# Kernel optimization log

Measured on AMD Instinct MI355X. Metric: run time of the kernel, lower is better.

The kernel has to match this reference:

```python
import jax, jax.numpy as jnp
from jax import lax

D_MODEL = 1024
BATCH = 16
SEQ = 4096
DEPTH = 1
DEC_BATCH = 32
DEC_SEQ = 64
PAST_LEN = 4096

CHUNK = 64
Q_BLOCK = 128
HEAD_DIM = 64
N_HEADS_A = 8
N_KV_A = 2
N_IDX_HEADS = 8
IDX_DIM = 64
TOPK_MAX = 256
N_HEADS_B = 8
MIX_WIDTH = (N_HEADS_A + N_HEADS_B) * HEAD_DIM
ROT_DIM = HEAD_DIM // 4
ROPE_THETA = 500000.0
D_FF = 2816
LN_EPS = 1e-5
ALPHA = (2.0 * DEPTH) ** 0.25
BETA = (8.0 * DEPTH) ** -0.25
COL_SIZES = (N_HEADS_A * HEAD_DIM, N_KV_A * HEAD_DIM, N_KV_A * HEAD_DIM,
             N_IDX_HEADS * IDX_DIM, IDX_DIM, N_IDX_HEADS,
             N_HEADS_B * HEAD_DIM, N_HEADS_B * HEAD_DIM, N_HEADS_B * HEAD_DIM, N_HEADS_B)
N_IN = sum(COL_SIZES)


def layer_norm(x, g, b):
    xf = x.astype(jnp.float32)
    mu = jnp.mean(xf, axis=-1, keepdims=True)
    var = jnp.mean(jnp.square(xf - mu), axis=-1, keepdims=True)
    return ((xf - mu) * lax.rsqrt(var + LN_EPS) * g.astype(jnp.float32) + b.astype(jnp.float32)).astype(x.dtype)


def swiglu(x, w_gate, w_up, w_down):
    return (jax.nn.silu(x @ w_gate) * (x @ w_up)) @ w_down


def macaron_half(x, g, b, w_gate, w_up, w_down):
    return layer_norm(ALPHA * x + 0.5 * swiglu(x, w_gate, w_up, w_down), g, b)


def partial_rope(x, pos):
    half = ROT_DIM // 2
    inv_freq = ROPE_THETA ** (-jnp.arange(half, dtype=jnp.float32) * 2.0 / ROT_DIM)
    ang = pos.astype(jnp.float32)[:, None] * inv_freq[None, :]
    cos = jnp.cos(ang)[None, :, None, :].astype(x.dtype)
    sin = jnp.sin(ang)[None, :, None, :].astype(x.dtype)
    x1 = x[..., :half]
    x2 = x[..., half:ROT_DIM]
    return jnp.concatenate([x1 * cos - x2 * sin, x2 * cos + x1 * sin, x[..., ROT_DIM:]], axis=-1)


def project(h, pos, w_in, b_f):
    B, T = h.shape[0], h.shape[1]
    z = h @ w_in
    parts = []
    off = 0
    for s in COL_SIZES:
        parts.append(z[..., off:off + s])
        off += s
    q_a, k_a, v_a, q_i, k_i, w_i, q_b, k_b, v_b, f_b = parts
    q_a = partial_rope(q_a.reshape(B, T, N_HEADS_A, HEAD_DIM), pos)
    k_a = partial_rope(k_a.reshape(B, T, N_KV_A, HEAD_DIM), pos)
    v_a = v_a.reshape(B, T, N_KV_A, HEAD_DIM)
    q_i = partial_rope(q_i.reshape(B, T, N_IDX_HEADS, IDX_DIM), pos)
    k_i = partial_rope(k_i.reshape(B, T, 1, IDX_DIM), pos)[:, :, 0]
    w_i = w_i * (N_IDX_HEADS ** -0.5)
    q_b = q_b.reshape(B, T, N_HEADS_B, HEAD_DIM)
    k_b = k_b.reshape(B, T, N_HEADS_B, HEAD_DIM)
    v_b = v_b.reshape(B, T, N_HEADS_B, HEAD_DIM)
    logf_b = jax.nn.log_sigmoid((f_b + b_f).astype(jnp.float32))
    return q_a, k_a, v_a, q_i, k_i, w_i, q_b, k_b, v_b, logf_b


def dsa_block(q, qi, wi, qpos, k, v, ki, k_sel):
    B, Tq = q.shape[0], q.shape[1]
    S = k.shape[1]
    rel = jax.nn.relu(jnp.einsum('bthi,bsi->bths', qi, ki) * (IDX_DIM ** -0.5))
    score = jnp.einsum('bth,bths->bts', wi, rel).astype(jnp.float32)
    qchunk = qpos // CHUNK
    admissible = (jnp.arange(S, dtype=jnp.int32) // CHUNK)[None, :] <= qchunk[:, None]
    score = jnp.where(admissible[None], score, -jnp.inf)
    _, idx = lax.top_k(score, k_sel)
    valid = (idx // CHUNK) <= qchunk[None, :, None]
    kg = jax.vmap(lambda kk, ii: kk[ii])(k, idx)
    vg = jax.vmap(lambda vv, ii: vv[ii])(v, idx)
    qg = q.reshape(B, Tq, N_KV_A, N_HEADS_A // N_KV_A, HEAD_DIM)
    logits = jnp.einsum('bthgd,btnhd->bthgn', qg, kg).astype(jnp.float32) * (HEAD_DIM ** -0.5)
    logits = jnp.where(valid[:, :, None, None, :], logits, -jnp.inf)
    p = jax.nn.softmax(logits, axis=-1).astype(v.dtype)
    o = jnp.einsum('bthgn,btnhd->bthgd', p, vg)
    return o.reshape(B, Tq, N_HEADS_A * HEAD_DIM)


def fox_block(q, cq, qpos, k, v, ck_t):
    B, Tq = q.shape[0], q.shape[1]
    S = k.shape[1]
    logits = jnp.einsum('bthd,bshd->bhts', q, k).astype(jnp.float32) * (HEAD_DIM ** -0.5)
    bias = jnp.transpose(cq, (0, 2, 1))[..., :, None] - ck_t[..., None, :]
    causal = jnp.arange(S, dtype=jnp.int32)[None, :] <= qpos[:, None]
    logits = jnp.where(causal, logits + bias, -jnp.inf)
    p = jax.nn.softmax(logits, axis=-1).astype(v.dtype)
    o = jnp.einsum('bhts,bshd->bthd', p, v)
    return o.reshape(B, Tq, N_HEADS_B * HEAD_DIM)


def mixer_prompt(q_a, k_a, v_a, q_i, k_i, w_i, q_b, k_b, v_b, logf_b):
    B, T = q_a.shape[0], q_a.shape[1]
    nb = T // Q_BLOCK
    k_sel = min(TOPK_MAX, T // 4)
    pos = jnp.arange(T, dtype=jnp.int32)
    cum = jnp.cumsum(logf_b, axis=1)
    ck_t = jnp.transpose(cum, (0, 2, 1))

    def blocks(a):
        return jnp.moveaxis(a.reshape((B, nb, Q_BLOCK) + a.shape[2:]), 1, 0)

    def body(xs):
        qa, qi, wi, qb, cq, qpos = xs
        oa = dsa_block(qa, qi, wi, qpos, k_a, v_a, k_i, k_sel)
        ob = fox_block(qb, cq, qpos, k_b, v_b, ck_t)
        return jnp.concatenate([oa, ob], axis=-1)

    out = lax.map(body, (blocks(q_a), blocks(q_i), blocks(w_i), blocks(q_b), blocks(cum),
                         pos.reshape(nb, Q_BLOCK)))
    return jnp.moveaxis(out, 0, 1).reshape(B, T, MIX_WIDTH)


def mixer_sample(q_a, k_a, v_a, q_i, k_i, w_i, q_b, k_b, v_b, logf_b, pos,
                 c_k_a, c_v_a, c_kidx, c_k_b, c_v_b, c_logf):
    past = c_k_a.shape[1]
    ka_all = jnp.concatenate([c_k_a, k_a], axis=1)
    va_all = jnp.concatenate([c_v_a, v_a], axis=1)
    ki_all = jnp.concatenate([c_kidx, k_i], axis=1)
    kb_all = jnp.concatenate([c_k_b, k_b], axis=1)
    vb_all = jnp.concatenate([c_v_b, v_b], axis=1)
    L = ka_all.shape[1]
    k_sel = min(TOPK_MAX, L // 4)
    cum = jnp.cumsum(jnp.concatenate([c_logf.astype(jnp.float32), logf_b], axis=1), axis=1)
    oa = dsa_block(q_a, q_i, w_i, pos, ka_all, va_all, ki_all, k_sel)
    ob = fox_block(q_b, cum[:, past:], pos, kb_all, vb_all, jnp.transpose(cum, (0, 2, 1)))
    return jnp.concatenate([oa, ob], axis=-1)


def setup_inputs(seed: int = 0) -> dict:
    key = jax.random.key(seed)
    ks = jax.random.split(key, 24)
    f32 = jnp.float32
    nrm = lambda k, shape, scale: jax.random.normal(k, shape, f32) * scale
    cache_rows = (DEPTH, DEC_BATCH, PAST_LEN)
    return {
        "x_prompt": nrm(ks[0], (BATCH, SEQ, D_MODEL), 1.0),
        "x_sample": nrm(ks[1], (DEC_BATCH, DEC_SEQ, D_MODEL), 1.0),
        "cache_k_a": nrm(ks[2], cache_rows + (N_KV_A, HEAD_DIM), 1.0),
        "cache_v_a": nrm(ks[3], cache_rows + (N_KV_A, HEAD_DIM), 1.0),
        "cache_kidx_a": nrm(ks[4], cache_rows + (IDX_DIM,), 1.0),
        "cache_k_b": nrm(ks[5], cache_rows + (N_HEADS_B, HEAD_DIM), 1.0),
        "cache_v_b": nrm(ks[6], cache_rows + (N_HEADS_B, HEAD_DIM), 1.0),
        "cache_logf_b": jax.nn.log_sigmoid(jax.random.uniform(ks[7], cache_rows + (N_HEADS_B,), f32, 1.0, 5.0)
                                           + nrm(ks[8], cache_rows + (N_HEADS_B,), 1.0)),
        "w_in": nrm(ks[9], (DEPTH, D_MODEL, N_IN), D_MODEL ** -0.5),
        "b_f": jax.random.uniform(ks[10], (DEPTH, N_HEADS_B), f32, 1.0, 5.0),
        "w_out": nrm(ks[11], (DEPTH, MIX_WIDTH, D_MODEL), BETA * MIX_WIDTH ** -0.5),
        "ln1_g": 1.0 + nrm(ks[12], (DEPTH, D_MODEL), 0.05),
        "ln1_b": nrm(ks[13], (DEPTH, D_MODEL), 0.02),
        "ffn1_w_gate": nrm(ks[14], (DEPTH, D_MODEL, D_FF), D_MODEL ** -0.5),
        "ffn1_w_up": nrm(ks[15], (DEPTH, D_MODEL, D_FF), D_MODEL ** -0.5),
        "ffn1_w_down": nrm(ks[16], (DEPTH, D_FF, D_MODEL), BETA * D_FF ** -0.5),
        "ln2_g": 1.0 + nrm(ks[17], (DEPTH, D_MODEL), 0.05),
        "ln2_b": nrm(ks[18], (DEPTH, D_MODEL), 0.02),
        "ln3_g": 1.0 + nrm(ks[19], (DEPTH, D_MODEL), 0.05),
        "ln3_b": nrm(ks[20], (DEPTH, D_MODEL), 0.02),
        "ffn2_w_gate": nrm(ks[21], (DEPTH, D_MODEL, D_FF), D_MODEL ** -0.5),
        "ffn2_w_up": nrm(ks[22], (DEPTH, D_MODEL, D_FF), D_MODEL ** -0.5),
        "ffn2_w_down": nrm(ks[23], (DEPTH, D_FF, D_MODEL), BETA * D_FF ** -0.5),
    }


def reference(x_prompt, x_sample, cache_k_a, cache_v_a, cache_kidx_a, cache_k_b, cache_v_b, cache_logf_b,
              w_in, b_f, w_out, ln1_g, ln1_b, ffn1_w_gate, ffn1_w_up, ffn1_w_down,
              ln2_g, ln2_b, ln3_g, ln3_b, ffn2_w_gate, ffn2_w_up, ffn2_w_down):
    seq = x_prompt.shape[1]
    dec_seq = x_sample.shape[1]
    past = cache_k_a.shape[2]
    pos_p = jnp.arange(seq, dtype=jnp.int32)
    pos_s = past + jnp.arange(dec_seq, dtype=jnp.int32)
    xp = x_prompt
    xs = x_sample
    rows_p = []
    rows_s = []
    for l in range(DEPTH):
        hp = macaron_half(xp, ln1_g[l], ln1_b[l], ffn1_w_gate[l], ffn1_w_up[l], ffn1_w_down[l])
        qa, ka, va, qi, ki, wi, qb, kb, vb, lfb = project(hp, pos_p, w_in[l], b_f[l])
        mp = mixer_prompt(qa, ka, va, qi, ki, wi, qb, kb, vb, lfb)
        hp = layer_norm(ALPHA * hp + mp @ w_out[l], ln2_g[l], ln2_b[l])
        xp = macaron_half(hp, ln3_g[l], ln3_b[l], ffn2_w_gate[l], ffn2_w_up[l], ffn2_w_down[l])
        rows_p.append((ka, va, ki, kb, vb, lfb))
        hs = macaron_half(xs, ln1_g[l], ln1_b[l], ffn1_w_gate[l], ffn1_w_up[l], ffn1_w_down[l])
        qa, ka, va, qi, ki, wi, qb, kb, vb, lfb = project(hs, pos_s, w_in[l], b_f[l])
        ms = mixer_sample(qa, ka, va, qi, ki, wi, qb, kb, vb, lfb, pos_s,
                          cache_k_a[l], cache_v_a[l], cache_kidx_a[l], cache_k_b[l], cache_v_b[l], cache_logf_b[l])
        hs = layer_norm(ALPHA * hs + ms @ w_out[l], ln2_g[l], ln2_b[l])
        xs = macaron_half(hs, ln3_g[l], ln3_b[l], ffn2_w_gate[l], ffn2_w_up[l], ffn2_w_down[l])
        rows_s.append((ka, va, ki, kb, vb, lfb))
    new_k_a_p, new_v_a_p, new_kidx_p, new_k_b_p, new_v_b_p, new_logf_p = [jnp.stack(a, axis=0) for a in zip(*rows_p)]
    new_k_a_s, new_v_a_s, new_kidx_s, new_k_b_s, new_v_b_s, new_logf_s = [jnp.stack(a, axis=0) for a in zip(*rows_s)]
    y_prompt = xp
    y_sample = xs
    return (y_prompt, y_sample,
            new_k_a_p, new_v_a_p, new_kidx_p, new_k_b_p, new_v_b_p, new_logf_p,
            new_k_a_s, new_v_a_s, new_kidx_s, new_k_b_s, new_v_b_s, new_logf_s)
```

## Files before the change

### kernel.hip

```cpp
#include <hip/hip_runtime.h>
#include <hip/hip_cooperative_groups.h>
#include <cstdio>
#include <cstdint>
namespace cg = cooperative_groups;

constexpr int NP = 65536, NS = 2048, NTOK = NP + NS, DMODEL = 1024, DFF = 2816, NPROJ = 3072;
constexpr float ALPHA_RES = 1.189207115002721f;
constexpr float LNEPS = 1e-5f;
constexpr size_t O_YP = 0, O_YS = 67108864, O_KAP = 69206016, O_VAP = 77594624, O_KIP = 85983232, O_KBP = 90177536, O_VBP = 123731968,
                 O_LFP = 157286400, O_KAS = 157810688, O_VAS = 158072832, O_KIS = 158334976, O_KBS = 158466048, O_VBS = 159514624, O_LFS = 160563200;

namespace pg8 {
#define PG8_LAS __attribute__((address_space(3)))
typedef unsigned short bf16_t;
typedef short bf16x8 __attribute__((ext_vector_type(8)));
typedef float f32x4 __attribute__((ext_vector_type(4)));
typedef unsigned u32x4 __attribute__((ext_vector_type(4)));
constexpr int BM = 256, BK = 64, HALF = 128, HTB = HALF * BK * 2  , STAGE_BYTES = 8 * HTB, NXCD = 8, WGM = 8;

__host__ __device__ __forceinline__ int lds_byte(int r, int c) { const int st = (r >> 4) * 2 + (c >> 5), rr = r & 15, cc = c & 31, ob = rr * 64 + cc * 2; return st * 1024 + (ob ^ (((ob >> 9) & 1) << 5)); }
__host__ __device__ __forceinline__ void stage_rc(int b, int& R, int& C) { const int st = b / 1024, sb = b % 1024, swz = sb ^ (((sb >> 9) & 1) << 5); R = (st >> 1) * 16 + swz / 64; C = (st & 1) * 32 + (swz % 64) / 2; }
__host__ __device__ __forceinline__ int perm32(int rho) { const int n = rho >> 4, i = rho & 15; return 8 * (i >> 2) + 4 * n + (i & 3); }

struct Unit { int pm, pn; };
// ... 264 lines not shown
__device__ __forceinline__ int crow(int r, int hi) { return (r & 3) + 8 * (r >> 2) + 4 * hi; }
__device__ __forceinline__ s16x4 vtr(lds_cptr p) { typedef short v4i16_t __attribute__((ext_vector_type(4))); return __builtin_bit_cast(s16x4, __builtin_amdgcn_ds_read_tr16_b64_v4i16((LAS v4i16_t*)p)); }
__device__ __forceinline__ float xhalf_max(float m) { auto rr = __builtin_amdgcn_permlane32_swap(__float_as_uint(m), __float_as_uint(m), false, false); return fmaxf(__uint_as_float(rr[0]), __uint_as_float(rr[1])); }
__device__ __forceinline__ float xhalf_sum(float m) { auto rr = __builtin_amdgcn_permlane32_swap(__float_as_uint(m), __float_as_uint(m), false, false); return __uint_as_float(rr[0]) + __uint_as_float(rr[1]); }
__device__ __forceinline__ void qkt(f32x16& p0, f32x16& p1, lds_cptr Kslot, lds_cptr qst, int lane, int r32, int hi) {
    lds_cptr kb = Kslot + hi * 1024 + r32 * 16;
    bf16x8 b0[4], b1[4], q[4];
#pragma unroll
    for (int d0 = 0; d0 < 4; ++d0) { b0[d0] = *(const LAS bf16x8*)(kb + d0 * 2048); b1[d0] = *(const LAS bf16x8*)(kb + d0 * 2048 + 512); q[d0] = *(const LAS bf16x8*)(qst + d0 * 1024 + lane * 16); }
    __builtin_amdgcn_sched_barrier(0);
#pragma unroll
    for (int d0 = 0; d0 < 4; ++d0) { p0 = __builtin_amdgcn_mfma_f32_32x32x16_bf16(b0[d0], q[d0], p0, 0, 0, 0); p1 = __builtin_amdgcn_mfma_f32_32x32x16_bf16(b1[d0], q[d0], p1, 0, 0, 0); }
}
__device__ __forceinline__ void pv(f32x16* o, lds_cptr vp, const u32x4* pw) {
    s16x4 lo[2][4], hi[2][4];
#pragma unroll
    for (int ks = 0; ks < 4; ++ks)
#pragma unroll
        for (int d0 = 0; d0 < 2; ++d0) { lo[d0][ks] = vtr(vp + d0 * 4096 + ks * 1024); hi[d0][ks] = vtr(vp + d0 * 4096 + ks * 1024 + 512); }
    __builtin_amdgcn_sched_barrier(0);
#pragma unroll
    for (int ks = 0; ks < 4; ++ks)
#pragma unroll
        for (int d0 = 0; d0 < 2; ++d0) {
            const bf16x8 b = (bf16x8){lo[d0][ks][0], lo[d0][ks][1], lo[d0][ks][2], lo[d0][ks][3], hi[d0][ks][0], hi[d0][ks][1], hi[d0][ks][2], hi[d0][ks][3]};
            o[d0] = __builtin_amdgcn_mfma_f32_32x32x16_bf16(__builtin_bit_cast(bf16x8, pw[ks]), b, o[d0], 0, 0, 0);
        }
}
struct WaveState { float m, l; f32x16 o[2]; };
__device__ __forceinline__ void ws_init(WaveState& s) { s.m = -INFINITY; s.l = 0.f; s.o[0] = f32x16{}; s.o[1] = f32x16{}; }
__device__ __forceinline__ void softmax_pv(WaveState& s, f32x16& p0, f32x16& p1, lds_cptr Vslot, LAS float* wsf, int lane, int r32, int hi) {
    float ra = fmaxf(p0[0], p1[0]), rb = fmaxf(p0[1], p1[1]);
#pragma unroll
    for (int r = 2; r < 16; r += 2) { ra = fmaxf(fmaxf(ra, p0[r]), p1[r]); rb = fmaxf(fmaxf(rb, p0[r + 1]), p1[r + 1]); }
    const float rm = xhalf_max(fmaxf(ra, rb));
    const float mn = fmaxf(s.m, rm), ms = (mn == -INFINITY) ? 0.f : mn;
    const float alpha = __builtin_amdgcn_exp2f(s.m - ms);
    typedef float f32x2v __attribute__((ext_vector_type(2)));
    f32x2v sa = {0.f, 0.f}, sb = {0.f, 0.f}; const f32x2v ms2 = {ms, ms};
#pragma unroll
    for (int r = 0; r < 16; r += 2) {
        f32x2v a = (f32x2v){p0[r], p0[r + 1]} - ms2, b = (f32x2v){p1[r], p1[r + 1]} - ms2;
        a.x = __builtin_amdgcn_exp2f(a.x); a.y = __builtin_amdgcn_exp2f(a.y); b.x = __builtin_amdgcn_exp2f(b.x); b.y = __builtin_amdgcn_exp2f(b.y);
        p0[r] = a.x; p0[r + 1] = a.y; p1[r] = b.x; p1[r + 1] = b.y; sa += a; sb += b; }
    sa += sb;
    s.l = s.l * alpha + (sa.x + sa.y); s.m = mn;
    if (__any(alpha != 1.0f)) {
        if (hi == 0) wsf[r32] = alpha;
#pragma unroll
        for (int j = 0; j < 4; ++j) { const f32x4 a = *(const LAS f32x4*)(wsf + 8 * j + 4 * hi);
#pragma unroll
            for (int i = 0; i < 4; ++i) { s.o[0][4 * j + i] *= a[i]; s.o[1][4 * j + i] *= a[i]; } }
    }
    u32x4 pw[4];
#pragma unroll
    for (int k = 0; k < 2; ++k) {
        pw[k]     = (u32x4){cvt_pk_bf16(p0[8 * k], p0[8 * k + 1]), cvt_pk_bf16(p0[8 * k + 2], p0[8 * k + 3]), cvt_pk_bf16(p0[8 * k + 4], p0[8 * k + 5]), cvt_pk_bf16(p0[8 * k + 6], p0[8 * k + 7])};
        pw[2 + k] = (u32x4){cvt_pk_bf16(p1[8 * k], p1[8 * k + 1]), cvt_pk_bf16(p1[8 * k + 2], p1[8 * k + 3]), cvt_pk_bf16(p1[8 * k + 4], p1[8 * k + 5]), cvt_pk_bf16(p1[8 * k + 6], p1[8 * k + 7])};
    }
    lds_cptr vp = Vslot + ((lane >> 4) & 1) * 32 + (lane & 3) * 8 + (4 * hi + ((lane & 15) >> 2)) * 64;
    pv(s.o, vp, pw);
}
__device__ __forceinline__ u32x4 pack8(f32x4 a, f32x4 b) { return (u32x4){cvt_pk_bf16(a[0], a[1]), cvt_pk_bf16(a[2], a[3]), cvt_pk_bf16(b[0], b[1]), cvt_pk_bf16(b[2], b[3])}; }
__device__ __forceinline__ void wave_store(WaveState& s, bf16_t* outp, LAS float* wsf, LAS bf16_t* stg, int lane, int r32, int hi) {
    const float lt = xhalf_sum(s.l);
    if (hi == 0) wsf[r32] = __builtin_amdgcn_rcpf(lt);
#pragma unroll
    for (int j = 0; j < 4; ++j) { const f32x4 a = *(const LAS f32x4*)(wsf + 8 * j + 4 * hi);
#pragma unroll
        for (int i = 0; i < 4; ++i) { const int r = 4 * j + i, orow = crow(r, hi);
            stg[orow * 64 + r32] = (bf16_t)(cvt_pk_bf16(s.o[0][r] * a[i], 0.f) & 0xffffu); stg[orow * 64 + 32 + r32] = (bf16_t)(cvt_pk_bf16(s.o[1][r] * a[i], 0.f) & 0xffffu); } }
#pragma unroll
    for (int i = 0; i < 4; ++i) { const int row = i * 8 + (lane >> 3), ch = lane & 7; const u32x4 v = *(const LAS u32x4*)(stg + row * 64 + ch * 8); *(u32x4*)(outp + (size_t)row * DMODEL + ch * 8) = v; }
}

struct SharedUnit {
    int NT, ncache; const float* Kc; const float* Vc; int pc; const bf16_t* Kn; const bf16_t* Vn; int pn;
    const bf16_t* qrow;
    bf16_t* outp;
    const float* ck; int qpos_w;
    const unsigned long long* bm;
    int ncw;
    int t0, dt;
};
template <int MODE> __device__ __forceinline__ void run_shared(const SharedUnit& U, lds_ptr lds) {
    const int tid = threadIdx.x, lane = tid & 63, r32 = lane & 31, hi = lane >> 5, wid = __builtin_amdgcn_readfirstlane(tid >> 6);
    LAS float* wsf = (LAS float*)(lds + L_WSF) + wid * 64; LAS bf16_t* stg = (LAS bf16_t*)(lds + L_OST) + wid * 2048;
    lds_ptr qst = lds + L_QST + wid * 4096;
#pragma unroll
    for (int d0 = 0; d0 < 4; ++d0) { const u32x4 w = *(const u32x4*)(U.qrow + d0 * 16 + hi * 8); u32x4 o;
#pragma unroll
        for (int i = 0; i < 4; ++i) o[i] = cvt_pk_bf16(__uint_as_float(w[i] << 16) * C2, __uint_as_float(w[i] & 0xffff0000u) * C2);
        *(LAS u32x4*)(qst + d0 * 1024 + lane * 16) = o; }
    WaveState st; ws_init(st);
    const int vkey = 16 * (wid & 3) + (lane >> 2), vd = (wid >> 2) * 32 + (lane & 3) * 8;
    f32x4 ak0, ak1, av0, av1, bk0, bk1, bv0, bv1; float ack = 0.f, bck = 0.f; unsigned long long abm = 0ull, bbm = 0ull, bmw0 = 0ull, bmw1 = 0ull;
#define SH_LOAD(S, i) do { const int t_ = tl; tl += U.dt; \
        if (t_ < U.ncache) { const float* kp = U.Kc + (size_t)(t_ * 64 + lane) * U.pc + wid * 8; const float* vp = U.Vc + (size_t)(t_ * 64 + vkey) * U.pc + vd; \
            S##k0 = *(const f32x4*)kp; S##k1 = *(const f32x4*)(kp + 4); S##v0 = *(const f32x4*)vp; S##v1 = *(const f32x4*)(vp + 4); } \
        else { const int tt = t_ - U.ncache; S##k0 = *(const f32x4*)(U.Kn + (size_t)(tt * 64 + lane) * U.pn + wid * 8); S##v0 = *(const f32x4*)(U.Vn + (size_t)(tt * 64 + vkey) * U.pn + vd); } \
        if (MODE == 0) { if (tid < 64) S##ck = U.ck[t_ * 64 + tid]; } else S##bm = U.bm[t_]; } while (0)
#define SH_WRITE(S, i, buf) do { const int t_ = tw; tw += U.dt; u32x4 kw, vw; \
        if (t_ < U.ncache) { kw = pack8(S##k0, S##k1); vw = pack8(S##v0, S##v1); } else { kw = __builtin_bit_cast(u32x4, S##k0); vw = __builtin_bit_cast(u32x4, S##v0); } \
        *(LAS u32x4*)(lds + L_KV + (buf) * 16384 + tid * 16) = kw; *(LAS u32x4*)(lds + L_KV + (buf) * 16384 + 8192 + tid * 16) = vw; \
        if (MODE == 0) { if (tid < 64) ((LAS float*)(lds + L_CKT))[(buf) * 64 + tid] = -S##ck * LOG2E; } else bmw##buf = S##bm; } while (0)
#define SH_COMPUTE(i, buf) do { const int t_ = tc; tc += U.dt; bool skip = wid >= U.ncw, partial = false; int qrel = 0; \
        if (MODE == 0) { const int k0 = t_ * 64; skip = skip || (k0 > U.qpos_w + 31); partial = k0 + 63 > U.qpos_w; qrel = U.qpos_w + r32 - k0; } \
        if (!skip) { f32x16 p0, p1; lds_cptr Ks = lds + L_KV + (buf) * 16384; \
            if (MODE == 0) { const LAS float* ckt = (const LAS float*)(lds + L_CKT) + (buf) * 64; \
                _Pragma("unroll") for (int j = 0; j < 4; ++j) { const f32x4 c0 = *(const LAS f32x4*)(ckt + 8 * j + 4 * hi), c1 = *(const LAS f32x4*)(ckt + 32 + 8 * j + 4 * hi); \
                    _Pragma("unroll") for (int e = 0; e < 4; ++e) { p0[4 * j + e] = c0[e]; p1[4 * j + e] = c1[e]; } } } \
            else { p0 = f32x16{}; p1 = f32x16{}; } \
            qkt(p0, p1, Ks, qst, lane, r32, hi); \
            if (MODE == 0) { if (partial) { _Pragma("unroll") for (int r = 0; r < 16; ++r) { const int kv = crow(r, hi); if (kv > qrel) p0[r] = -INFINITY; if (kv + 32 > qrel) p1[r] = -INFINITY; } } } \
            else { const int w0 = (int)((unsigned)bmw##buf >> (4 * hi)), w1 = (int)((unsigned)(bmw##buf >> 32) >> (4 * hi)); \
                _Pragma("unroll") for (int r = 0; r < 16; ++r) { const unsigned m0 = (unsigned)__builtin_amdgcn_sbfe(w0, (r & 3) + 8 * (r >> 2), 1), m1 = (unsigned)__builtin_amdgcn_sbfe(w1, (r & 3) + 8 * (r >> 2), 1); \
                    p0[r] = __uint_as_float((__float_as_uint(p0[r]) & m0) | (0xff800000u & ~m0)); p1[r] = __uint_as_float((__float_as_uint(p1[r]) & m1) | (0xff800000u & ~m1)); } } \
            softmax_pv(st, p0, p1, Ks + 8192, wsf, lane, r32, hi); } } while (0)
    int tl = U.t0, tw = U.t0, tc = U.t0;
    SH_LOAD(a, 0); if (U.NT > 1) SH_LOAD(b, 1);
    SH_WRITE(a, 0, 0);
    BAR_LDS();
    for (int i = 0; i < U.NT; i += 2) {
        if (i + 2 < U.NT) SH_LOAD(a, i + 2);
        SH_COMPUTE(i, 0);
        if (i + 1 < U.NT) SH_WRITE(b, i + 1, 1);
        BAR_LDS();
        if (i + 1 >= U.NT) break;
        if (i + 3 < U.NT) SH_LOAD(b, i + 3);
        SH_COMPUTE(i + 1, 1);
        if (i + 2 < U.NT) SH_WRITE(a, i + 2, 0);
        BAR_LDS();
    }
    if (wid < U.ncw) wave_store(st, U.outp, wsf, stg, lane, r32, hi);
#undef SH_LOAD
#undef SH_WRITE
#undef SH_COMPUTE
}
}

namespace idx {
constexpr int SCP = 4164;
constexpr int L_QW = 8 * SCP * 4;
__device__ __forceinline__ unsigned tokey(float f) { const unsigned u = __float_as_uint(f); return (u & 0x80000000u) ? ~u : (u | 0x80000000u); }
__device__ __forceinline__ unsigned fromkey(unsigned k) { return (k & 0x80000000u) ? (k & 0x7fffffffu) : ~k; }
struct Ptrs { const bf16_t* QI; const bf16_t* KI; const bf16_t* KIC; const float* WI; unsigned long long* BMP; unsigned long long* BMS; };
__device__ __forceinline__ void run_unit(bool samp, int b, int c, int qsub, const Ptrs& P, lds_ptr lds) {
    const int tid = threadIdx.x, lane = tid & 63, n32 = lane & 31, hi = lane >> 5, wid = __builtin_amdgcn_readfirstlane(tid >> 6);
    const int n_adm = samp ? 4160 : (c + 1) * 64;
    const int tok0 = samp ? NP + b * 64 + qsub * 8 : b * 4096 + c * 64 + qsub * 8;
    unsigned long long* bmrow = samp ? P.BMS + (size_t)(b * 64 + qsub * 8 + wid) * BMS_W : P.BMP + (size_t)(tok0 + wid) * 64;
    if (n_adm <= 256) { if (lane < n_adm / 64) bmrow[lane] = ~0ull; BAR_LDS(); return; }
    LAS float* SC = (LAS float*)lds;
    bf16x8 af[2][4]; f32x4 wv[2][2][2];
    { const int ql = 2 * ((n32 >> 2) & 1) + (n32 >> 4), head = 4 * ((n32 >> 3) & 1) + (n32 & 3);
#pragma unroll
      for (int mt = 0; mt < 2; ++mt) {
#pragma unroll
          for (int ks = 0; ks < 4; ++ks) af[mt][ks] = *(const bf16x8*)(P.QI + (size_t)(tok0 + 4 * mt + ql) * 512 + head * 64 + 16 * ks + 8 * hi);
#pragma unroll
          for (int a = 0; a < 2; ++a) { const float* wp = P.WI + (size_t)(tok0 + 4 * mt + 2 * hi + a) * 16; wv[mt][a][0] = *(const f32x4*)wp; wv[mt][a][1] = *(const f32x4*)(wp + 4); }
      } }
    const int ntiles = n_adm / 32;
    const bf16_t* kbase = samp ? P.KIC + (size_t)b * 4096 * 64 : P.KI + (size_t)b * 4096 * 64;
    const bf16_t* knew = P.KI + (size_t)(NP + b * 64) * 64;
    bf16x8 ring[4][4];
#define IX_LOAD1(i_, kt_) do { if ((kt_) < ntiles) { const int key = 32 * (kt_) + n32; \
            const bf16_t* kp = ((samp && key >= 4096) ? knew + (size_t)(key - 4096) * 64 : kbase + (size_t)key * 64) + 8 * hi; \
            _Pragma("unroll") for (int ks = 0; ks < 4; ++ks) ring[i_][ks] = *(const bf16x8*)(kp + 16 * ks); } } while (0)
#pragma unroll
    for (int i = 0; i < 4; ++i) IX_LOAD1(i, wid + 8 * i);
    for (int kt0 = wid; kt0 < ntiles; kt0 += 32) {
#pragma unroll
        for (int i = 0; i < 4; ++i) { const int kt = kt0 + 8 * i;
            if (kt < ntiles) {
                f32x16 acc0 = f32x16{}, acc1 = f32x16{};
#pragma unroll
                for (int ks = 0; ks < 4; ++ks) { acc0 = __builtin_amdgcn_mfma_f32_32x32x16_bf16(af[0][ks], ring[i][ks], acc0, 0, 0, 0); acc1 = __builtin_amdgcn_mfma_f32_32x32x16_bf16(af[1][ks], ring[i][ks], acc1, 0, 0, 0); }
                IX_LOAD1(i, kt + 32);
                float s0 = 0.f, s1 = 0.f, s2 = 0.f, s3 = 0.f;
#pragma unroll
                for (int r = 0; r < 8; ++r) { s0 += wv[0][0][r >> 2][r & 3] * fmaxf(acc0[r], 0.f); s1 += wv[0][1][r >> 2][r & 3] * fmaxf(acc0[8 + r], 0.f);
                                              s2 += wv[1][0][r >> 2][r & 3] * fmaxf(acc1[r], 0.f); s3 += wv[1][1][r >> 2][r & 3] * fmaxf(acc1[8 + r], 0.f); }
                LAS float* sp = SC + (2 * hi) * SCP + 32 * kt + n32;
                sp[0] = s0; sp[SCP] = s1; sp[4 * SCP] = s2; sp[5 * SCP] = s3;
            } }
    }
#undef IX_LOAD1
    BAR_LDS();
    const LAS float* row = SC + wid * SCP;
    const int nreg = n_adm / 64;
    float sv[65];
#pragma unroll
    for (int j = 0; j < 65; ++j) sv[j] = (j < nreg) ? row[j * 64 + lane] : -INFINITY;
    float t1 = -INFINITY, t2 = -INFINITY, t3 = -INFINITY, t4 = -INFINITY, t5 = -INFINITY, mn = INFINITY;
#pragma unroll
    for (int g_ = 0; g_ < 5; ++g_) if (g_ * 16 < nreg) {
#pragma unroll
        for (int jj = 0; jj < 16; ++jj) if (g_ * 16 + jj < 65) { const int j = g_ * 16 + jj; const float x = sv[j];
            const float n5 = __builtin_amdgcn_fmed3f(t4, t5, x), n4 = __builtin_amdgcn_fmed3f(t3, t4, x), n3 = __builtin_amdgcn_fmed3f(t2, t3, x), n2 = __builtin_amdgcn_fmed3f(t1, t2, x);
            t1 = fmaxf(t1, x); t2 = n2; t3 = n3; t4 = n4; t5 = n5; if (j < nreg) mn = fminf(mn, x); } }
    float rmax = t1, rmin = mn, sT = 0.5f * (t4 + t5), sG = t4 - t5;
#pragma unroll
    for (int o = 1; o < 64; o <<= 1) { rmax = fmaxf(rmax, __shfl_xor(rmax, o)); rmin = fminf(rmin, __shfl_xor(rmin, o)); sT += __shfl_xor(sT, o); sG += __shfl_xor(sG, o); }
    const float frac = 256.5f * (float)(nreg + 1) / (float)(n_adm + 1) - 4.0f;
    const float T0 = (sT + (0.5f - frac) * sG) * (1.0f / 64.0f), invrho = sG * (1.0f / 4096.0f);
#define IX_COUNT(T, out) do { int c_ = 0; \
        _Pragma("unroll") for (int g_ = 0; g_ < 5; ++g_) if (g_ * 16 < nreg) { \
            _Pragma("unroll") for (int jj = 0; jj < 16; ++jj) if (g_ * 16 + jj < 65) c_ += (sv[g_ * 16 + jj] > (T)) ? 1 : 0; } \
        int t_ = 0; _Pragma("unroll") for (int b_ = 0; b_ < 7; ++b_) t_ += __popcll(__ballot((c_ >> b_) & 1)) << b_; \
        out = t_; } while (0)
#define UNI_F(x) __uint_as_float((unsigned)__builtin_amdgcn_readfirstlane((int)__float_as_uint(x)))
    const float T0u = UNI_F(T0), invr = UNI_F(invrho);
    float lov = __uint_as_float(fromkey(tokey(UNI_F(rmin)) - 1u)), hiv = UNI_F(rmax), T = hiv; int clo = n_adm, chi = 0; unsigned klo = tokey(lov), khi = tokey(hiv);
    bool haveLo = false, haveHi = false, exact = false;
    for (int it = 0; it < 200; ++it) {
        if (khi - klo <= 1u) break;
        float g;
        if (haveLo && haveHi) g = hiv - (hiv - lov) * ((256.5f - (float)chi) / (float)(clo - chi));
        else if (haveLo) g = lov + 1.5f * ((float)clo - 256.0f) * invr;
// ... 218 lines not shown
#define ctl  ((unsigned*)(ws + WS_CTL))
#define ROPE ((float*)(ws + WS_ROPE))
#define W1C  ((bf16_t*)(ws + WS_W1C))
#define W1D  ((bf16_t*)(ws + WS_W1D))
#define W2C  ((bf16_t*)(ws + WS_W2C))
#define W2D  ((bf16_t*)(ws + WS_W2D))
#define WIN  ((bf16_t*)(ws + WS_WIN))
#define WOUT ((bf16_t*)(ws + WS_WOUT))
#define WI   ((float*)(ws + WS_WI))
#define CUMP ((float*)(ws + WS_CUMP))
#define CUMS ((float*)(ws + WS_CUMS))
#define BMS  ((unsigned long long*)(ws + WS_BMS))
#define BMP  ((unsigned long long*)(ws + WS_BMP))
#define XB   ((bf16_t*)(ws + WS_XB))
#define H1B  ((bf16_t*)(ws + WS_H1B))
#define MIX  ((bf16_t*)(ws + WS_MIX))
#define ACT  ((bf16_t*)(ws + WS_ACT))
#define Z    ACT
#define QA   (Z)
#define KA   (Z + (size_t)NTOK * 512)
#define VA   (Z + (size_t)NTOK * 640)
#define QI   (Z + (size_t)NTOK * 768)
#define KI   (Z + (size_t)NTOK * 1280)
#define QB   (Z + (size_t)NTOK * 1344)
#define KB   (Z + (size_t)NTOK * 1856)
#define VB   (Z + (size_t)NTOK * 2368)
#define H2B  XB
#define KIC  ((bf16_t*)(ws + WS_KIC))
    bf16_t* T = (bf16_t*)(ws + WS_END);
#define IN(k) (a.ph_lo <= (k) && (k) < a.ph_hi)
#define SEAM(k) do { if (IN(k) && IN((k) + 1)) { if ((k) == 0) grid.sync(); else xcd_barrier(xbar); } } while (0)

    if (IN(0)) {
        if (blockIdx.x == 0 && tid < 64) ctl[tid] = 0u;
        LAS float* scr = (LAS float*)(lds + wid * 16384);
        constexpr int I_G = 16 * 88, I_D = 44 * 32, I_IN = 16 * 91, I_O = 16 * 32, NIT = 6 * I_G + I_IN + I_O;
        for (int it = gw; it < NIT; it += ngw) {
            int r = it;
            if (r < I_G) { transpose_item<1>(a.in[13], 1024, DFF, W1C, scr, r, lane); continue; } r -= I_G;
            if (r < I_G) { transpose_item<2>(a.in[14], 1024, DFF, W1C, scr, r, lane); continue; } r -= I_G;
            if (r < I_D) { transpose_item<0>(a.in[15], DFF, 1024, W1D, scr, r, lane); continue; } r -= I_D;
            if (r < I_G) { transpose_item<1>(a.in[20], 1024, DFF, W2C, scr, r, lane); continue; } r -= I_G;
            if (r < I_G) { transpose_item<2>(a.in[21], 1024, DFF, W2C, scr, r, lane); continue; } r -= I_G;
            if (r < I_D) { transpose_item<0>(a.in[22], DFF, 1024, W2D, scr, r, lane); continue; } r -= I_D;
            if (r < I_IN) { transpose_item<3>(a.in[8], 1024, 2896, WIN, scr, r, lane); continue; } r -= I_IN;
            transpose_item<0>(a.in[10], 1024, 1024, WOUT, scr, r, lane);
        }
        const int gt = blockIdx.x * 512 + tid, ngt = G * 512;
        for (int i = gt; i < (NPROJ - 2896) * 1024 / 8; i += ngt) ((u32x4*)(WIN + (size_t)2896 * 1024))[i] = (u32x4){0u, 0u, 0u, 0u};
#pragma unroll 4
        for (int i = gt; i < NTOK * 128; i += ngt) {
            const int r = i >> 7, c8 = (i & 127) * 8; const float* src = (r < NP) ? a.in[0] + (size_t)r * 1024 + c8 : a.in[1] + (size_t)(r - NP) * 1024 + c8;
            ((u32x4*)XB)[i] = att::pack8(*(const f32x4*)src, *(const f32x4*)(src + 4)); }
#pragma unroll 4
        for (int i = gt; i < 32 * 4096 * 8; i += ngt) { const float* src = a.in[4] + (size_t)i * 8; ((u32x4*)KIC)[i] = att::pack8(*(const f32x4*)src, *(const f32x4*)(src + 4)); }
        for (int i = gt; i < 4160 * 8; i += ngt) {
            const int pos = i >> 3, f = i & 7;
            const double invd = (f == 0) ? 1.0 : (f == 1) ? 0.19392274474868576 : (f == 2) ? 0.03760603093086393 : (f == 3) ? 0.007292664737217109 : (f == 4) ? 0.001414213562373095
                              : (f == 5) ? 0.0002742481756762073 : (f == 6) ? 5.318295896944988e-05 : 1.031338537721246e-05;
            const float ang = (float)pos * (float)invd;
            const double ad = (double)ang, n = __builtin_rint(ad * 0.15915494309189535), rr = (ad - n * 6.283185307179586) - n * 2.4492935982947064e-16;
            double sn, cs; sincos_small(rr, sn, cs);
            ROPE[pos * 16 + f] = (float)cs; ROPE[pos * 16 + 8 + f] = (float)sn; }
    }
    SEAM(0);
    if (IN(1)) { pg8::Gemm g{XB, W1C, NTOK, 2 * DFF, 1024}; pg8::StaticOrder S; S.init(NTOK, 2 * DFF, G, (int)blockIdx.x); pg8::EpiSwiglu E{ACT};
        pg8::gemm_phase<pg8::EpiSwiglu, pg8::StaticOrder, true, true>(lds, g, S, E); }
    SEAM(1);
    if (IN(2)) { pg8::Gemm g{ACT, W1D, NTOK, 1024, DFF}; pg8::StaticOrder S; S.init(NTOK, 1024, G, (int)blockIdx.x); pg8::EpiRes<false> E{a.in[0], a.in[1], nullptr, T, 0.5f};
        pg8::gemm_phase<pg8::EpiRes<false>, pg8::StaticOrder, true, true>(lds, g, S, E); }
    SEAM(2);
    if (IN(3)) ln_phase(T, a.in[11], a.in[12], H1B, nullptr, gw, ngw, lane);
    SEAM(3);
    if (IN(4)) { pg8::Gemm g{H1B, WIN, NTOK, NPROJ, 1024}; pg8::StaticOrder S; S.init(NTOK, NPROJ, G, (int)blockIdx.x); pg8::EpiProj E{Z, WI, ROPE, out};
        pg8::gemm_phase<pg8::EpiProj, pg8::StaticOrder, true, true>(lds, g, S, E); }
    SEAM(4);
    if (IN(5)) for (int rep = 0; rep < PROBE_R5; ++rep) {
        if (rep) grid.sync();
        if (wid == 0 && blockIdx.x < 48) {
            const int s = (int)blockIdx.x;
            if (s < 16) cumsum_batch(a.in[7], 0, WI + (size_t)s * 4096 * 16 + 8, out + O_LFP + (size_t)s * 4096 * 8, a.in[9], 64, CUMP + (size_t)s * 8 * 4096, lane);
            else { const int b = s - 16; cumsum_batch(a.in[7] + (size_t)b * 4096 * 8, 4096, WI + (size_t)(NP + b * 64) * 16 + 8, out + O_LFS + (size_t)b * 64 * 8, a.in[9], 65, CUMS + (size_t)b * 8 * 4160, lane); }
        }
        const idx::Ptrs P{QI, KI, KIC, WI, BMP, BMS};
        LAS unsigned* qw = (LAS unsigned*)(lds + idx::L_QW);
        unsigned* ctr = ctl + (rep ? 2 : 0); unsigned unext = 0u;
        if (tid == 0) *qw = atomicAdd(ctr, 1u);
        BAR_LDS();
        for (;;) {
            const int u = (int)*qw; if (u >= 8448) break;
            if (tid == 0) unext = atomicAdd(ctr, 1u);
            if (u < 256) idx::run_unit(true, u >> 3, 0, u & 7, P, (lds_ptr)lds);
            else { const int j = u - 256, rem = j & 127; idx::run_unit(false, rem >> 3, 63 - (j >> 7), rem & 7, P, (lds_ptr)lds); }
            if (tid == 0) *qw = unext;
            BAR_LDS();
        }
    }
    SEAM(5);
    if (IN(6)) for (int rep = 0; rep < PROBE_R6; ++rep) {
        if (rep) grid.sync();
        const int r32 = lane & 31;
        for (int k = 0;; ++k) {
            const int u = k * G + ((k & 1) ? (G - 1 - (int)blockIdx.x) : (int)blockIdx.x); if (u >= 64 + 4352) break;
            att::SharedUnit U{}; U.ncw = 8; U.t0 = 0; U.dt = 1; U.Kc = a.in[2]; U.Vc = a.in[3]; U.pc = 128; U.Kn = KA; U.Vn = VA; U.pn = 128; U.ck = CUMP; U.bm = BMP;
            const int i = u - 64, grp = i / 17, w17 = i % 17;
            if (u < 64) {
                const int b = u >> 1, kvh = u & 1, g = wid & 3, half = wid >> 2, tokw = NP + b * 64 + 32 * half;
                U.NT = 65; U.ncache = 64; U.Kc = a.in[2] + (size_t)b * 4096 * 128 + kvh * 64; U.Vc = a.in[3] + (size_t)b * 4096 * 128 + kvh * 64; U.pc = 128;
                U.Kn = KA + (size_t)(NP + b * 64) * 128 + kvh * 64; U.Vn = VA + (size_t)(NP + b * 64) * 128 + kvh * 64; U.pn = 128;
                U.qrow = QA + (size_t)(tokw + r32) * 512 + (kvh * 4 + g) * 64; U.outp = MIX + (size_t)tokw * DMODEL + (kvh * 4 + g) * 64;
                U.bm = BMS + (size_t)(b * 64 + 32 * half + r32) * BMS_W;
                att::run_shared<1>(U, (lds_ptr)lds);
            } else if (w17 == 16) {
                const int b = grp >> 3, h = grp & 7, cwv = wid < 2 ? wid : 0, tokw = NP + b * 64 + 32 * cwv;
                U.ncw = 2; U.NT = 65; U.ncache = 64; U.Kc = a.in[5] + (size_t)b * 4096 * 512 + h * 64; U.Vc = a.in[6] + (size_t)b * 4096 * 512 + h * 64; U.pc = 512;
                U.Kn = KB + (size_t)(NP + b * 64) * 512 + h * 64; U.Vn = VB + (size_t)(NP + b * 64) * 512 + h * 64; U.pn = 512;
                U.qrow = QB + (size_t)(tokw + r32) * 512 + h * 64; U.outp = MIX + (size_t)tokw * DMODEL + 512 + h * 64;
                U.ck = CUMS + (size_t)(b * 8 + h) * 4160; U.qpos_w = 4096 + 32 * cwv; { int dt_ = -1; asm volatile("" : "+s"(dt_)); U.t0 = 64; U.dt = dt_; }
                att::run_shared<0>(U, (lds_ptr)lds);
            } else {
                int p = grp * 16 + w17, L = 64;
                for (; L > 1; --L) { const int n = 32 + ((L & 3) == 0 ? 128 : 0); if (p < n) break; p -= n; }
                if ((L & 3) == 0 && p < 128) {
                    const int b = p >> 3, h = p & 7, qb = L / 4 - 1, tokw = b * 4096 + 256 * qb + 32 * wid;
                    U.NT = 4 * (qb + 1); U.ncache = 0; U.Kn = KB + (size_t)b * 4096 * 512 + h * 64; U.Vn = VB + (size_t)b * 4096 * 512 + h * 64; U.pn = 512;
                    U.qrow = QB + (size_t)(tokw + r32) * 512 + h * 64; U.outp = MIX + (size_t)tokw * DMODEL + 512 + h * 64;
                    U.ck = CUMP + (size_t)(b * 8 + h) * 4096; U.qpos_w = 256 * qb + 32 * wid; { int dt_ = -1; asm volatile("" : "+s"(dt_)); U.t0 = U.NT - 1; U.dt = dt_; }
                    att::run_shared<0>(U, (lds_ptr)lds);
                } else {
                    if ((L & 3) == 0) p -= 128;
                    const int b = p >> 1, kvh = p & 1, c = L - 1, g = wid & 3, half = wid >> 2, tokw = b * 4096 + 64 * c + 32 * half;
                    U.NT = c + 1; U.ncache = 0; U.Kn = KA + (size_t)b * 4096 * 128 + kvh * 64; U.Vn = VA + (size_t)b * 4096 * 128 + kvh * 64; U.pn = 128;
                    U.qrow = QA + (size_t)(tokw + r32) * 512 + (kvh * 4 + g) * 64; U.outp = MIX + (size_t)tokw * DMODEL + (kvh * 4 + g) * 64;
                    U.bm = BMP + (size_t)(tokw + r32) * 64;
                    att::run_shared<1>(U, (lds_ptr)lds);
                }
            }
            BAR_LDS();
        }
    }
    SEAM(6);
    if (IN(7)) { pg8::Gemm g{MIX, WOUT, NTOK, 1024, 1024}; pg8::StaticOrder S; S.init(NTOK, 1024, G, (int)blockIdx.x); pg8::EpiRes<true> E{nullptr, nullptr, H1B, T, 1.0f};
        pg8::gemm_phase<pg8::EpiRes<true>, pg8::StaticOrder, true, true>(lds, g, S, E); }
    SEAM(7);
    if (IN(8)) ln_phase(T, a.in[16], a.in[17], H2B, nullptr, gw, ngw, lane);
    SEAM(8);
    if (IN(9)) { pg8::Gemm g{H2B, W2C, NTOK, 2 * DFF, 1024}; pg8::StaticOrder S; S.init(NTOK, 2 * DFF, G, (int)blockIdx.x); pg8::EpiSwiglu E{ACT};
        pg8::gemm_phase<pg8::EpiSwiglu, pg8::StaticOrder, true, true>(lds, g, S, E); }
    SEAM(9);
    if (IN(10)) { pg8::Gemm g{ACT, W2D, NTOK, 1024, DFF}; pg8::StaticOrder S; S.init(NTOK, 1024, G, (int)blockIdx.x); pg8::EpiRes<true> E{nullptr, nullptr, H2B, T, 0.5f};
        pg8::gemm_phase<pg8::EpiRes<true>, pg8::StaticOrder, true, true>(lds, g, S, E); }
    SEAM(10);
    if (IN(11)) ln_phase(T, a.in[18], a.in[19], nullptr, out, gw, ngw, lane);
#undef IN
#undef SEAM
}

#ifndef MK_SPLIT
#define MK_SPLIT 0
#endif
extern "C" void kernel_launch(void* const* d_in, const int* in_sizes, int n_in, void* d_out, int out_size, void* d_ws, size_t ws_size, hipStream_t stream) {
    static int grid = 0;
    if (grid == 0) {
        if (n_in != 23 || ws_size < WS_END + 132 * MiB) { fprintf(stderr, "kernel_launch: bad inputs (n_in %d, ws %zu, need %zu)\n", n_in, ws_size, (size_t)WS_END); grid = -1; return; }
        int dev = 0, cus = 0, per_cu = 0;
        hipGetDevice(&dev); hipDeviceGetAttribute(&cus, hipDeviceAttributeMultiprocessorCount, dev);
        if (hipFuncSetAttribute((const void*)mega, hipFuncAttributeMaxDynamicSharedMemorySize, LDS_BYTES) != hipSuccess) { fprintf(stderr, "hipFuncSetAttribute failed\n"); grid = -1; return; }
        hipOccupancyMaxActiveBlocksPerMultiprocessor(&per_cu, (const void*)mega, 512, LDS_BYTES);
        if (per_cu < 1) { fprintf(stderr, "occupancy query says %d blocks per CU\n", per_cu); per_cu = 1; }
        (void)hipGetLastError();
        grid = cus;
    }
    if (grid < 0) return;
    if (hipMemsetAsync((char*)d_ws + WS_CTL, 0, 65536, stream) != hipSuccess) { fprintf(stderr, "kernel_launch: hipMemsetAsync failed\n"); return; }
    Args a{};
    for (int i = 0; i < 23; ++i) a.in[i] = (const float*)d_in[i];
    a.out = (float*)d_out; a.ws = (unsigned char*)d_ws;
#if MK_SPLIT
    for (int p = 0; p < NPHASE; ++p) { a.ph_lo = p; a.ph_hi = p + 1; void* args[] = {&a};
        hipError_t e = hipLaunchCooperativeKernel((const void*)mega, dim3(grid), dim3(512), args, LDS_BYTES, stream);
        if (e != hipSuccess) { fprintf(stderr, "cooperative launch failed: %s\n", hipGetErrorString(e)); return; } }
#else
    a.ph_lo = 0; a.ph_hi = NPHASE; void* args[] = {&a};
    hipError_t e = hipLaunchCooperativeKernel((const void*)mega, dim3(grid), dim3(512), args, LDS_BYTES, stream);
    if (e != hipSuccess) fprintf(stderr, "cooperative launch failed: %s (grid %d)\n", hipGetErrorString(e), grid);
#endif
}
```

Before: 5.291 ms.

## Skip decayed FoX key tiles early using a Cauchy-Schwarz score bound

Adds a pass that computes the per-(batch,head) maximum squared key norm for FoX prompt keys and stores it with atomicMax. The prompt FoX attention sweep runs from the newest key tile backwards. Each wave bounds every remaining logit by |q|·max|k| plus the cumulative log-forget, and once that bound sits far below the running max, the wave votes to skip. When all waves agree, the block exits the tile loop early. This removes work on key tiles whose softmax weight is negligible because of forget-gate decay. In exchange it adds a key-norm reduction pass, extra LDS vote traffic, and a dependence on the threshold being conservative enough to keep accuracy.

```diff
diff --git a/kernel.hip b/kernel.hip
--- a/kernel.hip
+++ b/kernel.hip
@@ -370,16 +370,20 @@
     const unsigned long long* bm;
     int ncw;
     int t0, dt;
+    float kmax2;
 };
 template <int MODE> __device__ __forceinline__ void run_shared(const SharedUnit& U, lds_ptr lds) {
     const int tid = threadIdx.x, lane = tid & 63, r32 = lane & 31, hi = lane >> 5, wid = __builtin_amdgcn_readfirstlane(tid >> 6);
     LAS float* wsf = (LAS float*)(lds + L_WSF) + wid * 64; LAS bf16_t* stg = (LAS bf16_t*)(lds + L_OST) + wid * 2048;
-    lds_ptr qst = lds + L_QST + wid * 4096;
+    lds_ptr qst = lds + L_QST + wid * 4096; float qn2 = 0.f;
 #pragma unroll
     for (int d0 = 0; d0 < 4; ++d0) { const u32x4 w = *(const u32x4*)(U.qrow + d0 * 16 + hi * 8); u32x4 o;
 #pragma unroll
-        for (int i = 0; i < 4; ++i) o[i] = cvt_pk_bf16(__uint_as_float(w[i] << 16) * C2, __uint_as_float(w[i] & 0xffff0000u) * C2);
+        for (int i = 0; i < 4; ++i) { const float qa = __uint_as_float(w[i] << 16) * C2, qb = __uint_as_float(w[i] & 0xffff0000u) * C2; qn2 += qa * qa + qb * qb; o[i] = cvt_pk_bf16(qa, qb); }
         *(LAS u32x4*)(qst + d0 * 1024 + lane * 16) = o; }
+    qn2 += __shfl_xor(qn2, 32);
+    const float ubq = sqrtf(qn2 * fmaxf(U.kmax2, 0.f)) * 1.02f + 0.01f;
+    LAS unsigned* votes = (LAS unsigned*)(lds + L_Q + 64);
     WaveState st; ws_init(st);
     const int vkey = 16 * (wid & 3) + (lane >> 2), vd = (wid >> 2) * 32 + (lane & 3) * 8;
     f32x4 ak0, ak1, av0, av1, bk0, bk1, bv0, bv1; float ack = 0.f, bck = 0.f; unsigned long long abm = 0ull, bbm = 0ull, bmw0 = 0ull, bmw1 = 0ull;
@@ -393,7 +397,10 @@
         *(LAS u32x4*)(lds + L_KV + (buf) * 16384 + tid * 16) = kw; *(LAS u32x4*)(lds + L_KV + (buf) * 16384 + 8192 + tid * 16) = vw; \
         if (MODE == 0) { if (tid < 64) ((LAS float*)(lds + L_CKT))[(buf) * 64 + tid] = -S##ck * LOG2E; } else bmw##buf = S##bm; } while (0)
 #define SH_COMPUTE(i, buf) do { const int t_ = tc; tc += U.dt; bool skip = wid >= U.ncw, partial = false; int qrel = 0; \
-        if (MODE == 0) { const int k0 = t_ * 64; skip = skip || (k0 > U.qpos_w + 31); partial = k0 + 63 > U.qpos_w; qrel = U.qpos_w + r32 - k0; } \
+        if (MODE == 0) { const int k0 = t_ * 64; const bool csk = k0 > U.qpos_w + 31; partial = k0 + 63 > U.qpos_w; qrel = U.qpos_w + r32 - k0; \
+            if (U.kmax2 >= 0.f) { const float cl = ((const LAS float*)(lds + L_CKT))[(buf) * 64 + 63]; \
+                const bool wall = __all(skip || (!csk && (ubq + cl - st.m < -160.0f))); if (lane == 0) votes[(buf) * 8 + wid] = wall ? 1u : 0u; skip = skip || wall; } \
+            skip = skip || csk; } \
         if (!skip) { f32x16 p0, p1; lds_cptr Ks = lds + L_KV + (buf) * 16384; \
             if (MODE == 0) { const LAS float* ckt = (const LAS float*)(lds + L_CKT) + (buf) * 64; \
                 _Pragma("unroll") for (int j = 0; j < 4; ++j) { const f32x4 c0 = *(const LAS f32x4*)(ckt + 8 * j + 4 * hi), c1 = *(const LAS f32x4*)(ckt + 32 + 8 * j + 4 * hi); \
@@ -409,12 +416,15 @@
     SH_LOAD(a, 0); if (U.NT > 1) SH_LOAD(b, 1);
     SH_WRITE(a, 0, 0);
     BAR_LDS();
+#define SH_DONE(par) ((MODE == 0) && U.kmax2 >= 0.f && __builtin_amdgcn_readfirstlane((int)(votes[(par) * 8] & votes[(par) * 8 + 1] & votes[(par) * 8 + 2] & votes[(par) * 8 + 3] & votes[(par) * 8 + 4] & votes[(par) * 8 + 5] & votes[(par) * 8 + 6] & votes[(par) * 8 + 7])) != 0)
     for (int i = 0; i < U.NT; i += 2) {
+        if (i > 0 && SH_DONE(1)) break;
         if (i + 2 < U.NT) SH_LOAD(a, i + 2);
         SH_COMPUTE(i, 0);
         if (i + 1 < U.NT) SH_WRITE(b, i + 1, 1);
         BAR_LDS();
         if (i + 1 >= U.NT) break;
+        if (SH_DONE(0)) break;
         if (i + 3 < U.NT) SH_LOAD(b, i + 3);
         SH_COMPUTE(i + 1, 1);
         if (i + 2 < U.NT) SH_WRITE(a, i + 2, 0);
@@ -424,6 +434,7 @@
 #undef SH_LOAD
 #undef SH_WRITE
 #undef SH_COMPUTE
+#undef SH_DONE
 }
 }
 
@@ -808,6 +819,16 @@
             if (s < 16) cumsum_batch(a.in[7], 0, WI + (size_t)s * 4096 * 16 + 8, out + O_LFP + (size_t)s * 4096 * 8, a.in[9], 64, CUMP + (size_t)s * 8 * 4096, lane);
             else { const int b = s - 16; cumsum_batch(a.in[7] + (size_t)b * 4096 * 8, 4096, WI + (size_t)(NP + b * 64) * 16 + 8, out + O_LFS + (size_t)b * 64 * 8, a.in[9], 65, CUMS + (size_t)b * 8 * 4160, lane); }
         }
+        for (int it = gw; it < 128 * 64; it += ngw) {
+            const int bh = it >> 6, row = (bh >> 3) * 4096 + (it & 63) * 64 + lane; const u32x4* kp = (const u32x4*)(KB + (size_t)row * 512 + (bh & 7) * 64); float n2 = 0.f;
+#pragma unroll
+            for (int q = 0; q < 8; ++q) { const u32x4 w = kp[q];
+#pragma unroll
+                for (int e = 0; e < 4; ++e) { const float x0 = __uint_as_float(w[e] << 16), x1 = __uint_as_float(w[e] & 0xffff0000u); n2 += x0 * x0 + x1 * x1; } }
+#pragma unroll
+            for (int o = 1; o < 64; o <<= 1) n2 = fmaxf(n2, __shfl_xor(n2, o));
+            if (lane == 0) atomicMax(ctl + 1024 + bh, __float_as_uint(n2));
+        }
         const idx::Ptrs P{QI, KI, KIC, WI, BMP, BMS};
         LAS unsigned* qw = (LAS unsigned*)(lds + idx::L_QW);
         unsigned* ctr = ctl + (rep ? 2 : 0); unsigned unext = 0u;
@@ -828,7 +849,7 @@
         const int r32 = lane & 31;
         for (int k = 0;; ++k) {
             const int u = k * G + ((k & 1) ? (G - 1 - (int)blockIdx.x) : (int)blockIdx.x); if (u >= 64 + 4352) break;
-            att::SharedUnit U{}; U.ncw = 8; U.t0 = 0; U.dt = 1; U.Kc = a.in[2]; U.Vc = a.in[3]; U.pc = 128; U.Kn = KA; U.Vn = VA; U.pn = 128; U.ck = CUMP; U.bm = BMP;
+            att::SharedUnit U{}; U.ncw = 8; U.t0 = 0; U.dt = 1; U.kmax2 = -1.0f; U.Kc = a.in[2]; U.Vc = a.in[3]; U.pc = 128; U.Kn = KA; U.Vn = VA; U.pn = 128; U.ck = CUMP; U.bm = BMP;
             const int i = u - 64, grp = i / 17, w17 = i % 17;
             if (u < 64) {
                 const int b = u >> 1, kvh = u & 1, g = wid & 3, half = wid >> 2, tokw = NP + b * 64 + 32 * half;
@@ -851,7 +872,7 @@
                     const int b = p >> 3, h = p & 7, qb = L / 4 - 1, tokw = b * 4096 + 256 * qb + 32 * wid;
                     U.NT = 4 * (qb + 1); U.ncache = 0; U.Kn = KB + (size_t)b * 4096 * 512 + h * 64; U.Vn = VB + (size_t)b * 4096 * 512 + h * 64; U.pn = 512;
                     U.qrow = QB + (size_t)(tokw + r32) * 512 + h * 64; U.outp = MIX + (size_t)tokw * DMODEL + 512 + h * 64;
-                    U.ck = CUMP + (size_t)(b * 8 + h) * 4096; U.qpos_w = 256 * qb + 32 * wid; { int dt_ = -1; asm volatile("" : "+s"(dt_)); U.t0 = U.NT - 1; U.dt = dt_; }
+                    U.ck = CUMP + (size_t)(b * 8 + h) * 4096; U.qpos_w = 256 * qb + 32 * wid; U.kmax2 = __uint_as_float(ctl[1024 + b * 8 + h]); { int dt_ = -1; asm volatile("" : "+s"(dt_)); U.t0 = U.NT - 1; U.dt = dt_; }
                     att::run_shared<0>(U, (lds_ptr)lds);
                 } else {
                     if ((L & 3) == 0) p -= 128;
```

After: 5.216 ms. About the same (-1.4%).
